# Kernel tuning notes

Measured on AMD Instinct MI355X. Metric: run time of the kernel, lower is better.

The kernel has to match this reference:

```python
"""One hybrid decoder layer (Hymba-style parallel head groups, DeepNorm post-LN).

Inputs: x (BATCH, SEQ, D_MODEL) float32 plus per-layer parameters stacked on a leading DEPTH axis.
Output: (BATCH, SEQ, D_MODEL).

Per layer:
  proj = x @ w_in + b_in   (single combined projection; columns partitioned among head groups)
  group A: LongNet-style dilated causal attention, mixture over (window, dilation) in
           {(128,1),(512,4),(2048,16)}; each pattern uses keys at distances 0, d, 2d, ..., window,
           gathered by stride; per-head outputs combined with weights = softmax denominators
  group B: causal sliding-window (128) grouped-query attention with learned per-head sinks
  both groups: rotary positions (theta 10000, full head dim) on q/k; per-group RMSNorm;
  concatenation over groups -> w_out
  x <- LayerNorm(alpha * x + mixer(x));  x <- LayerNorm(alpha * x + SwiGLU(x))
"""
import math
import jax, jax.numpy as jnp
from jax import lax
import numpy as np

D_MODEL = 2048
BATCH = 1
SEQ = 16384
DEPTH = 1

MIX_WIDTH = D_MODEL
A_HEAD_DIM = 128
A_WIDTH = MIX_WIDTH // 2
A_HEADS = A_WIDTH // A_HEAD_DIM
A_PATTERNS = ((128, 1), (512, 4), (2048, 16))
B_HEAD_DIM = 64
B_WIDTH = MIX_WIDTH - A_WIDTH
B_HEADS = B_WIDTH // B_HEAD_DIM
B_KV_HEADS = 2
B_GROUP = B_HEADS // B_KV_HEADS
B_KV_WIDTH = B_KV_HEADS * B_HEAD_DIM
B_WINDOW = 128
IN_WIDTH = 3 * A_WIDTH + B_WIDTH + 2 * B_KV_WIDTH
FF_MULTIPLE = 256
D_FF = ((8 * D_MODEL + 3 * FF_MULTIPLE - 1) // (3 * FF_MULTIPLE)) * FF_MULTIPLE
BLOCK = 128
ROPE_THETA = 10000.0
ALPHA = (2 * DEPTH) ** 0.25
BETA = (8 * DEPTH) ** -0.25
LN_EPS = 1e-5
RMS_EPS = 1e-6


def layer_norm(x, g, b):
    xf = x.astype(jnp.float32)
    mu = xf.mean(-1, keepdims=True)
    var = jnp.square(xf - mu).mean(-1, keepdims=True)
    return ((xf - mu) * lax.rsqrt(var + LN_EPS) * g + b).astype(x.dtype)


def rms_norm(x, g):
    xf = x.astype(jnp.float32)
    return xf * lax.rsqrt(jnp.square(xf).mean(-1, keepdims=True) + RMS_EPS) * g


def rope(x, pos):
    half = x.shape[-1] // 2
    inv_freq = ROPE_THETA ** (-jnp.arange(half, dtype=jnp.float32) / half)
    ang = pos.astype(jnp.float32)[:, None] * inv_freq[None, :]
    cos = jnp.cos(ang)[None, :, None, :]
    sin = jnp.sin(ang)[None, :, None, :]
    x1 = x[..., :half].astype(jnp.float32)
    x2 = x[..., half:].astype(jnp.float32)
    return jnp.concatenate([x1 * cos - x2 * sin, x2 * cos + x1 * sin], axis=-1).astype(x.dtype)


def banded_attention(q, k, v, max_dist):
    """Causal banded attention in blocks of BLOCK queries.
    q (N, L, KV, G, D); k, v (N, L, KV, D); L a multiple of BLOCK; max_dist <= BLOCK.
    Query at m attends keys at m - max_dist .. m. Returns (o, mx, l):
    o (N, L, KV, G, D) normalised by its own denominator, row max mx and denominator l (N, L, KV, G), f32."""
    N, L, KV, G, D = q.shape
    nb = L // BLOCK
    qb = (q * (1.0 / math.sqrt(D))).reshape(N, nb, BLOCK, KV, G, D)

    def with_prev(t):
        t = t.reshape(N, nb, BLOCK, KV, D)
        prev = jnp.pad(t, ((0, 0), (1, 0), (0, 0), (0, 0), (0, 0)))[:, :-1]
        return jnp.concatenate([prev, t], axis=2)

    kk = with_prev(k)
    vv = with_prev(v)
    s = jnp.einsum('nbqkgd,nbskd->nbkgqs', qb, kk, preferred_element_type=jnp.float32)
    qi = jnp.arange(BLOCK)[:, None]
    kj = jnp.arange(2 * BLOCK)[None, :]
    dist = qi + BLOCK - kj
    band = (dist >= 0) & (dist <= max_dist)
    key_pos = jnp.arange(nb)[:, None] * BLOCK + jnp.arange(2 * BLOCK)[None, :] - BLOCK
    valid = band[None, :, :] & (key_pos >= 0)[:, None, :]
    s = jnp.where(valid[None, :, None, None], s, -jnp.inf)
    mx = s.max(-1)
    p = jnp.exp(s - mx[..., None])
    l = p.sum(-1)
    o = jnp.einsum('nbkgqs,nbskd->nbqkgd', p, vv.astype(jnp.float32))
    mx = jnp.moveaxis(mx, -1, 2)
    l = jnp.moveaxis(l, -1, 2)
    o = o / l[..., None]
    return (o.reshape(N, L, KV, G, D), mx.reshape(N, L, KV, G), l.reshape(N, L, KV, G))


def dilated_mixture_attention(q, k, v):
    """LongNet mixture of dilations, causal. q, k, v (B, S, H, D) -> (B, S, H, D) f32.
    Pattern (w, d): keys at distances 0, d, ..., w from the query, gathered by stride d
    (position t = m*d + r lives in residue class r at index m), then a band of w/d+1 keys."""
    B, S, H, D = q.shape
    outs, maxes, dens = [], [], []
    for window, dil in A_PATTERNS:
        L = S // dil
        Lp = -(-L // BLOCK) * BLOCK

        def stride_gather(t):
            t = jnp.swapaxes(t.reshape(B, L, dil, H, D), 1, 2).reshape(B * dil, L, H, D)
            return jnp.pad(t, ((0, 0), (0, Lp - L), (0, 0), (0, 0)))

        def unstride(t):
            t = t[:, :L, :, 0]
            t = t.reshape((B, dil, L) + t.shape[2:])
            return jnp.swapaxes(t, 1, 2).reshape((B, S) + t.shape[3:])

        o, mx, l = banded_attention(stride_gather(q)[:, :, :, None], stride_gather(k),
                                    stride_gather(v), window // dil)
        outs.append(unstride(o))
        maxes.append(unstride(mx))
        dens.append(unstride(l))
    o = jnp.stack(outs)
    mx = jnp.stack(maxes)
    l = jnp.stack(dens)
    w = l * jnp.exp(mx - mx.max(0))
    return (w[..., None] * o).sum(0) / w.sum(0)[..., None]


def sink_window_attention(q, k, v, sinks):
    """Sliding-window GQA with per-head sinks. q (B,S,KV,G,D), k,v (B,S,KV,D), sinks (KV*G,)."""
    o, mx, l = banded_attention(q, k, v, B_WINDOW - 1)
    sink = sinks.astype(jnp.float32).reshape(B_KV_HEADS, B_GROUP)
    m_all = jnp.maximum(mx, sink)
    num = l * jnp.exp(mx - m_all)
    return o * (num / (num + jnp.exp(sink - m_all)))[..., None]


def token_mixer(x, w_in, b_in, sinks, g_mix_a, g_mix_b, w_out):
    B, S, _ = x.shape
    pos = jnp.arange(S)
    proj = jnp.einsum('bsd,de->bse', x, w_in) + b_in
    cuts = [A_WIDTH, 2 * A_WIDTH, 3 * A_WIDTH, 3 * A_WIDTH + B_WIDTH, 3 * A_WIDTH + B_WIDTH + B_KV_WIDTH]
    qa, ka, va, qb, kb, vb = jnp.split(proj, cuts, axis=-1)
    qa = rope(qa.reshape(B, S, A_HEADS, A_HEAD_DIM), pos)
    ka = rope(ka.reshape(B, S, A_HEADS, A_HEAD_DIM), pos)
    va = va.reshape(B, S, A_HEADS, A_HEAD_DIM)
    ya = dilated_mixture_attention(qa, ka, va).reshape(B, S, A_WIDTH)
    qb = rope(qb.reshape(B, S, B_HEADS, B_HEAD_DIM), pos).reshape(B, S, B_KV_HEADS, B_GROUP, B_HEAD_DIM)
    kb = rope(kb.reshape(B, S, B_KV_HEADS, B_HEAD_DIM), pos)
    vb = vb.reshape(B, S, B_KV_HEADS, B_HEAD_DIM)
    yb = sink_window_attention(qb, kb, vb, sinks).reshape(B, S, B_WIDTH)
    y = jnp.concatenate([rms_norm(ya, g_mix_a), rms_norm(yb, g_mix_b)], axis=-1).astype(x.dtype)
    return jnp.einsum('bse,ed->bsd', y, w_out)


def swiglu(x, w_up, w_down):
    gate, up = jnp.split(jnp.einsum('bsd,df->bsf', x, w_up), 2, axis=-1)
    return jnp.einsum('bsf,fd->bsd', jax.nn.silu(gate) * up, w_down)


def setup_inputs(seed: int = 0) -> dict:
    key = jax.random.key(seed)
    ks = jax.random.split(key, 14)
    f32 = jnp.float32
    x = jax.random.normal(ks[0], (BATCH, SEQ, D_MODEL), f32)
    col_scale = jnp.asarray(np.concatenate([
        np.ones(2 * A_WIDTH, np.float32), np.full(A_WIDTH, BETA, np.float32),
        np.ones(B_WIDTH + B_KV_WIDTH, np.float32), np.full(B_KV_WIDTH, BETA, np.float32)]))
    w_in = jax.random.normal(ks[1], (DEPTH, D_MODEL, IN_WIDTH), f32) * (D_MODEL ** -0.5) * col_scale
    b_in = 0.02 * jax.random.normal(ks[2], (DEPTH, IN_WIDTH), f32)
    sinks = 0.5 * jax.random.normal(ks[3], (DEPTH, B_HEADS), f32)
    g_mix_a = 1.0 + 0.02 * jax.random.normal(ks[4], (DEPTH, A_WIDTH), f32)
    g_mix_b = 1.0 + 0.02 * jax.random.normal(ks[5], (DEPTH, B_WIDTH), f32)
    w_out = jax.random.normal(ks[6], (DEPTH, MIX_WIDTH, D_MODEL), f32) * (MIX_WIDTH ** -0.5) * BETA
    ln1_g = 1.0 + 0.02 * jax.random.normal(ks[7], (DEPTH, D_MODEL), f32)
    ln1_b = 0.02 * jax.random.normal(ks[8], (DEPTH, D_MODEL), f32)
    w_up = jax.random.normal(ks[9], (DEPTH, D_MODEL, 2 * D_FF), f32) * (D_MODEL ** -0.5) * BETA
    w_down = jax.random.normal(ks[10], (DEPTH, D_FF, D_MODEL), f32) * (D_FF ** -0.5) * BETA
    ln2_g = 1.0 + 0.02 * jax.random.normal(ks[11], (DEPTH, D_MODEL), f32)
    ln2_b = 0.02 * jax.random.normal(ks[12], (DEPTH, D_MODEL), f32)
    return {"x": x, "w_in": w_in, "b_in": b_in, "sinks": sinks, "g_mix_a": g_mix_a,
            "g_mix_b": g_mix_b, "w_out": w_out, "ln1_g": ln1_g, "ln1_b": ln1_b,
            "w_up": w_up, "w_down": w_down, "ln2_g": ln2_g, "ln2_b": ln2_b}


def reference(x, w_in, b_in, sinks, g_mix_a, g_mix_b, w_out, ln1_g, ln1_b, w_up, w_down, ln2_g, ln2_b):
    for i in range(DEPTH):
        mix = token_mixer(x, w_in[i], b_in[i], sinks[i], g_mix_a[i], g_mix_b[i], w_out[i])
        x = layer_norm(ALPHA * x + mix, ln1_g[i], ln1_b[i])
        x = layer_norm(ALPHA * x + swiglu(x, w_up[i], w_down[i]), ln2_g[i], ln2_b[i])
    return x
```

## Files before the change

kernel.hip:

```cpp
#include <hip/hip_runtime.h>
#include <hip/hip_cooperative_groups.h>
#include <cstdio>
#include <cstdint>
#include <cmath>
namespace pg8 {
#define PG8_LAS __attribute__((address_space(3)))
typedef unsigned short bf16_t;
typedef short bf16x8 __attribute__((ext_vector_type(8)));
typedef float f32x4 __attribute__((ext_vector_type(4)));
typedef unsigned u32x4 __attribute__((ext_vector_type(4)));
constexpr int BM = 256, BK = 64, HALF = 128, HTB = HALF * BK * 2  , STAGE_BYTES = 8 * HTB, NXCD = 8, WGM = 8;

__host__ __device__ __forceinline__ int lds_byte(int r, int c) { const int st = (r >> 4) * 2 + (c >> 5), rr = r & 15, cc = c & 31, ob = rr * 64 + cc * 2; return st * 1024 + (ob ^ (((ob >> 9) & 1) << 5)); }
__host__ __device__ __forceinline__ void stage_rc(int b, int& R, int& C) { const int st = b / 1024, sb = b % 1024, swz = sb ^ (((sb >> 9) & 1) << 5); R = (st >> 1) * 16 + swz / 64; C = (st & 1) * 32 + (swz % 64) / 2; }
__host__ __device__ __forceinline__ int perm32(int rho) { const int n = rho >> 4, i = rho & 15; return 8 * (i >> 2) + 4 * n + (i & 3); }

struct Unit { int pm, pn; };
struct Gemm { const bf16_t* A; const bf16_t* Bt; int M, N, K; };

struct StaticOrder {
    int nM, nN, nwg, G, c;
    __host__ __device__ void init(int M, int N, int G_, int c_) { nM = M / BM; nN = N / BM; nwg = nM * nN; G = G_; c = c_; }
    __host__ __device__ bool next(int i, Unit& u) const {
        const long L = (long)i * G + c; if (L >= nwg) return false;
        int wgid = (int)L; { const int q = nwg / NXCD, r = nwg % NXCD, xcd = wgid % NXCD, off = wgid / NXCD; wgid = (xcd < r ? xcd * (q + 1) : r * (q + 1) + (xcd - r) * q) + off; }
        const int nig = WGM * nN, gid = wgid / nig, fm = gid * WGM, gsz = (nM - fm) < WGM ? (nM - fm) : WGM;
        u.pm = fm + ((wgid % nig) % gsz); u.pn = (wgid % nig) / gsz; return true;
    }
    __device__ __forceinline__ void a_ready(const Unit&) const {}
    __device__ __forceinline__ void done(const Unit&) const {}
};

__device__ __forceinline__ unsigned cvt_pk_bf16(float lo, float hi) { unsigned r; asm volatile("v_cvt_pk_bf16_f32 %0, %1, %2" : "=v"(r) : "v"(lo), "v"(hi)); return r; }
struct EpiBf16 {
    static constexpr bool PERM = true, AFTER_DRAIN = false;
    bf16_t* O; int ldc; const float* bias;
    __device__ __forceinline__ void operator()(const f32x4 (&acc)[2][2][4][2], const Unit& u, int wr, int wc, int fr, int fq) const {
        const int row0 = u.pm * BM + wr * 64 + fr; const int col0 = u.pn * BM + wc * 32 + 8 * fq;
        f32x4 bv[2][2];
#pragma unroll
        for (int bj = 0; bj < 2; ++bj)
#pragma unroll
            for (int n = 0; n < 2; ++n) bv[bj][n] = *(const f32x4*)(bias + col0 + bj * HALF + 4 * n);
#pragma unroll
        for (int ai = 0; ai < 2; ++ai)
#pragma unroll
            for (int m = 0; m < 4; ++m) { bf16_t* rowp = O + (size_t)(row0 + ai * HALF + m * 16) * ldc + col0;
#pragma unroll
                for (int bj = 0; bj < 2; ++bj) { const f32x4 v0 = acc[ai][bj][m][0] + bv[bj][0], v1 = acc[ai][bj][m][1] + bv[bj][1];
                    u32x4 w; w.x = cvt_pk_bf16(v0[0], v0[1]); w.y = cvt_pk_bf16(v0[2], v0[3]); w.z = cvt_pk_bf16(v1[0], v1[1]); w.w = cvt_pk_bf16(v1[2], v1[3]);
                    *(u32x4*)(rowp + bj * HALF) = w; } }
    }
};
struct EpiRes {
    static constexpr bool PERM = false, AFTER_DRAIN = false;
    const float* base; float* out; int ldc; float alpha;
    __device__ __forceinline__ void operator()(const f32x4 (&acc)[2][2][4][2], const Unit& u, int wr, int wc, int fr, int fq) const {
        const int col0 = u.pn * BM + wc * 32 + 4 * fq;
#pragma unroll
        for (int ai = 0; ai < 2; ++ai)
#pragma unroll
            for (int m = 0; m < 4; ++m) { const size_t off = (size_t)(u.pm * BM + ai * HALF + wr * 64 + m * 16 + fr) * ldc + col0;
#pragma unroll
                for (int bj = 0; bj < 2; ++bj)
#pragma unroll
                    for (int n = 0; n < 2; ++n) { const f32x4 bs = *(const f32x4*)(base + off + bj * HALF + n * 16);
                        *(f32x4*)(out + off + bj * HALF + n * 16) = bs * alpha + acc[ai][bj][m][n]; } }
    }
};
struct EpiSwiglu {
    static constexpr bool PERM = true, AFTER_DRAIN = false;
    bf16_t* O; int ldc;
    __device__ __forceinline__ void operator()(const f32x4 (&acc)[2][2][4][2], const Unit& u, int wr, int wc, int fr, int fq) const {
        const int row0 = u.pm * BM + wr * 64 + fr; const int col0 = u.pn * HALF + wc * 32 + 8 * fq;
#pragma unroll
        for (int ai = 0; ai < 2; ++ai)
#pragma unroll
            for (int m = 0; m < 4; ++m) { bf16_t* rowp = O + (size_t)(row0 + ai * HALF + m * 16) * ldc + col0;
                float hv[8];
#pragma unroll
                for (int n = 0; n < 2; ++n)
#pragma unroll
                    for (int i = 0; i < 4; ++i) { const float gt = acc[ai][0][m][n][i], up = acc[ai][1][m][n][i];
                        const float sg = __builtin_amdgcn_rcpf(1.0f + __builtin_amdgcn_exp2f(-1.44269504089f * gt));
                        hv[n * 4 + i] = gt * sg * up; }
                u32x4 w; w.x = cvt_pk_bf16(hv[0], hv[1]); w.y = cvt_pk_bf16(hv[2], hv[3]); w.z = cvt_pk_bf16(hv[4], hv[5]); w.w = cvt_pk_bf16(hv[6], hv[7]);
                *(u32x4*)rowp = w; }
    }
};

template <class Epi, class Sched, bool ALIGN_EPI = false, bool SP2 = false>
__device__ __forceinline__ void gemm_phase(PG8_LAS unsigned char* lds, const Gemm g, const Sched& S, const Epi& E) {
    const int tid = threadIdx.x, wid = __builtin_amdgcn_readfirstlane(tid >> 6), lane = tid & 63, wr = wid >> 2, wc = wid & 3, fr = lane & 15, fq = lane >> 4;
    const int K = g.K, nt = K / BK;
    unsigned voffA[2], voffB[2];
#pragma unroll
    for (int i = 0; i < 2; ++i) { int R, C; stage_rc(tid * 16 + i * 8192, R, C); const int Rb = Epi::PERM ? ((R & ~31) + perm32(R & 31)) : R;
        voffA[i] = (unsigned)(R * K + C) * 2u; voffB[i] = (unsigned)(Rb * K + C) * 2u; }
    const size_t kstep = (size_t)(BK * 2);
    const size_t hstep = (size_t)HALF * K * 2;
    const size_t tstep = 2 * hstep;
    const unsigned ldsw = (unsigned)wid * 1024u;
    const int aoff = lds_byte(wr * 64 + fr, fq * 8), boff = lds_byte(wc * 32 + fr, fq * 8);
#define PG8_SA(b, h) (((b) * 2 + (h)) * HTB)
#define PG8_SB(b, h) ((4 + (b) * 2 + (h)) * HTB)
#define PG8_STAGE(bufoff, gbase, voff) do { _Pragma("unroll") for (int _i = 0; _i < 2; ++_i) \
        __builtin_amdgcn_global_load_lds((const unsigned*)((const char*)(gbase) + (voff)[_i]), (PG8_LAS unsigned*)(lds + (bufoff) + ldsw + _i * 8192), 16, 0, 0); } while (0)
#define PG8_LDA(dst, b, h) do { _Pragma("unroll") for (int m = 0; m < 4; ++m) _Pragma("unroll") for (int k = 0; k < 2; ++k) dst[m][k] = *(const PG8_LAS bf16x8*)(lds + PG8_SA(b, h) + aoff + m * 2048 + k * 1024); } while (0)
#define PG8_LDB(dst, b, h) do { _Pragma("unroll") for (int n = 0; n < 2; ++n) _Pragma("unroll") for (int k = 0; k < 2; ++k) dst[n][k] = *(const PG8_LAS bf16x8*)(lds + PG8_SB(b, h) + boff + n * 2048 + k * 1024); } while (0)
#define PG8_MMA(ai, bj, At, Bt) do { __builtin_amdgcn_s_setprio(1); _Pragma("unroll") for (int m = 0; m < 4; ++m) _Pragma("unroll") for (int n = 0; n < 2; ++n) _Pragma("unroll") for (int k = 0; k < 2; ++k) \
        acc[ai][bj][m][n] = __builtin_amdgcn_mfma_f32_16x16x32_bf16(Bt[n][k], At[m][k], acc[ai][bj][m][n], 0, 0, 0); __builtin_amdgcn_s_setprio(0); } while (0)
#define PG8_WAIT_V(n) asm volatile("s_waitcnt vmcnt(" #n ")" ::: "memory")
#define PG8_WAIT_L(n) asm volatile("s_waitcnt lgkmcnt(" #n ")" ::: "memory")
#define PG8_BAR __builtin_amdgcn_s_barrier()
#define PG8_SCHED __builtin_amdgcn_sched_barrier(0)
    Unit cur, nxt; int ui = 0;
    if (!S.next(0, cur)) return;
    f32x4 acc[2][2][4][2];
#pragma unroll
    for (int a = 0; a < 2; ++a)
#pragma unroll
        for (int b = 0; b < 2; ++b)
#pragma unroll
            for (int m = 0; m < 4; ++m)
#pragma unroll
                for (int n = 0; n < 2; ++n) acc[a][b][m][n] = (f32x4){0.f, 0.f, 0.f, 0.f};
    bf16x8 At[4][2], B0[2][2], B1[2][2];
    const char* cA = (const char*)g.A + (size_t)cur.pm * tstep; const char* cB = (const char*)g.Bt + (size_t)cur.pn * tstep;
    S.a_ready(cur);
    if constexpr (SP2) {
        PG8_STAGE(PG8_SB(0, 0), cB, voffB); PG8_STAGE(PG8_SB(0, 1), cB + hstep, voffB); PG8_STAGE(PG8_SA(0, 0), cA, voffA); PG8_STAGE(PG8_SA(0, 1), cA + hstep, voffA);
        if (wr == 1) PG8_BAR;
        PG8_WAIT_V(2); PG8_BAR;
        PG8_STAGE(PG8_SB(1, 0), cB + kstep, voffB); PG8_STAGE(PG8_SA(1, 0), cA + kstep, voffA); PG8_STAGE(PG8_SB(1, 1), cB + hstep + kstep, voffB);
        PG8_WAIT_V(6); PG8_BAR;
    } else {
        PG8_STAGE(PG8_SB(0, 0), cB, voffB); PG8_STAGE(PG8_SA(0, 0), cA, voffA); PG8_STAGE(PG8_SB(0, 1), cB + hstep, voffB); PG8_STAGE(PG8_SA(0, 1), cA + hstep, voffA);
        if (wr == 1) PG8_BAR;
        PG8_WAIT_V(4); PG8_BAR;
        PG8_STAGE(PG8_SB(1, 0), cB + kstep, voffB); PG8_STAGE(PG8_SA(1, 0), cA + kstep, voffA); PG8_STAGE(PG8_SB(1, 1), cB + hstep + kstep, voffB);
        PG8_WAIT_V(6); PG8_BAR;
    }
    for (;;) {
        const bool has_next = S.next(ui + 1, nxt);
        const char* nA = has_next ? (const char*)g.A + (size_t)nxt.pm * tstep : cA; const char* nB = has_next ? (const char*)g.Bt + (size_t)nxt.pn * tstep : cB;
        for (int t = 0; t < nt; t += 2) {
            const bool last = (t == nt - 2);
            const char* a1 = cA + (size_t)(t + 1) * kstep;
            const char* a2 = last ? nA : cA + (size_t)(t + 2) * kstep; const char* b2 = last ? nB : cB + (size_t)(t + 2) * kstep;
            const char* a3 = a2 + kstep; const char* b3 = b2 + kstep;
            if (last && has_next) S.a_ready(nxt);
            if constexpr (SP2) {
            PG8_LDB(B0, 0, 0); PG8_LDB(B1, 0, 1); PG8_SCHED; PG8_LDA(At, 0, 0); PG8_STAGE(PG8_SA(1, 1), a1 + hstep, voffA);
            PG8_WAIT_V(8); PG8_WAIT_L(0); PG8_BAR; PG8_MMA(0, 0, At, B0); PG8_MMA(0, 1, At, B1); PG8_BAR; PG8_SCHED;
            PG8_LDA(At, 0, 1); PG8_STAGE(PG8_SB(0, 0), b2, voffB); PG8_STAGE(PG8_SB(0, 1), b2 + hstep, voffB); PG8_STAGE(PG8_SA(0, 0), a2, voffA);
            PG8_WAIT_V(8); PG8_WAIT_L(0); PG8_BAR; PG8_MMA(1, 0, At, B0); PG8_MMA(1, 1, At, B1); PG8_BAR; PG8_SCHED;
            PG8_LDB(B0, 1, 0); PG8_LDB(B1, 1, 1); PG8_SCHED; PG8_LDA(At, 1, 0); PG8_STAGE(PG8_SA(0, 1), a2 + hstep, voffA);
            PG8_WAIT_V(8); PG8_WAIT_L(0); PG8_BAR; PG8_MMA(0, 0, At, B0); PG8_MMA(0, 1, At, B1); PG8_BAR; PG8_SCHED;
            PG8_LDA(At, 1, 1); PG8_STAGE(PG8_SB(1, 0), b3, voffB); PG8_STAGE(PG8_SB(1, 1), b3 + hstep, voffB); PG8_STAGE(PG8_SA(1, 0), a3, voffA);
            PG8_WAIT_V(8); PG8_WAIT_L(0); PG8_BAR; PG8_MMA(1, 0, At, B0); PG8_MMA(1, 1, At, B1); PG8_BAR; PG8_SCHED;
            } else {
            PG8_LDB(B0, 0, 0); PG8_SCHED; PG8_LDA(At, 0, 0); PG8_STAGE(PG8_SA(1, 1), a1 + hstep, voffA);
            PG8_WAIT_L(8); PG8_BAR; PG8_WAIT_L(0); PG8_MMA(0, 0, At, B0); PG8_BAR; PG8_SCHED;
            PG8_LDB(B1, 0, 1); PG8_STAGE(PG8_SB(0, 0), b2, voffB);
            PG8_BAR; PG8_WAIT_L(0); PG8_MMA(0, 1, At, B1); PG8_BAR;
            PG8_LDA(At, 0, 1); PG8_STAGE(PG8_SA(0, 0), a2, voffA);
            PG8_BAR; PG8_WAIT_L(0); PG8_MMA(1, 0, At, B0); PG8_BAR; PG8_SCHED;
            PG8_STAGE(PG8_SB(0, 1), b2 + hstep, voffB);
            PG8_WAIT_V(6); PG8_BAR; PG8_MMA(1, 1, At, B1); PG8_BAR;
            PG8_LDB(B0, 1, 0); PG8_SCHED; PG8_LDA(At, 1, 0); PG8_STAGE(PG8_SA(0, 1), a2 + hstep, voffA);
            PG8_WAIT_L(8); PG8_BAR; PG8_WAIT_L(0); PG8_MMA(0, 0, At, B0); PG8_BAR; PG8_SCHED;
            PG8_LDB(B1, 1, 1); PG8_STAGE(PG8_SB(1, 0), b3, voffB);
            PG8_BAR; PG8_WAIT_L(0); PG8_MMA(0, 1, At, B1); PG8_BAR;
            PG8_LDA(At, 1, 1); PG8_STAGE(PG8_SA(1, 0), a3, voffA);
            PG8_BAR; PG8_WAIT_L(0); PG8_MMA(1, 0, At, B0); PG8_BAR; PG8_SCHED;
            PG8_STAGE(PG8_SB(1, 1), b3 + hstep, voffB);
            PG8_WAIT_V(6); PG8_BAR; PG8_MMA(1, 1, At, B1); PG8_BAR;
            }
        }
        if constexpr (ALIGN_EPI) { if (wr == 0) PG8_BAR; }
        if constexpr (!Epi::AFTER_DRAIN) { E(acc, cur, wr, wc, fr, fq); S.done(cur); }
        if (!has_next) break;
#pragma unroll
        for (int a = 0; a < 2; ++a)
#pragma unroll
            for (int b = 0; b < 2; ++b)
#pragma unroll
                for (int m = 0; m < 4; ++m)
#pragma unroll
                    for (int n = 0; n < 2; ++n) acc[a][b][m][n] = (f32x4){0.f, 0.f, 0.f, 0.f};
        cur = nxt; cA = nA; cB = nB; ++ui;
        if constexpr (ALIGN_EPI) { if (wr == 1) PG8_BAR; }
    }
    PG8_WAIT_V(0);
    if constexpr (!ALIGN_EPI) { if (wr == 0) PG8_BAR; }
    PG8_BAR;
    if constexpr (Epi::AFTER_DRAIN) { E.fused(acc, cur, wr, wc, fr, fq, lds, wid, lane); S.done(cur); }
#undef PG8_SA
#undef PG8_SB
#undef PG8_STAGE
#undef PG8_LDA
#undef PG8_LDB
#undef PG8_MMA
#undef PG8_WAIT_V
#undef PG8_WAIT_L
#undef PG8_BAR
#undef PG8_SCHED
}
}

namespace cg = cooperative_groups;
#define GAS __attribute__((address_space(1)))
#define LAS __attribute__((address_space(3)))
typedef unsigned short bf16;
typedef unsigned v4u __attribute__((ext_vector_type(4)));
typedef unsigned v2u __attribute__((ext_vector_type(2)));
typedef float f32x4 __attribute__((ext_vector_type(4)));
typedef short bf16x8 __attribute__((ext_vector_type(8)));
typedef short s16x4 __attribute__((ext_vector_type(4)));

constexpr int NWAVES = 8, NTHREADS = NWAVES * 64;
constexpr int S = 16384, DM = 2048, INW = 4352, DFF = 5632, NUP = 2 * DFF;
constexpr int QA_OFF = 0, KA_OFF = 1024, VA_OFF = 2048, QB_OFF = 3072, KB_OFF = 4096, VB_OFF = 4224;
constexpr float ALPHA = 1.189207115002721f;
constexpr float LN_EPS = 1e-5f, RMS_EPS = 1e-6f;
constexpr int LDS_BYTES = 147456;

constexpr size_t MiB = 1u << 20;
constexpr size_t WS_SSQ = 0;
constexpr size_t WS_COSA = 1 * MiB, WS_SINA = 5 * MiB, WS_COSB = 9 * MiB, WS_SINB = 11 * MiB;
constexpr size_t WS_WI = 16 * MiB, WS_WO = 33 * MiB, WS_WU = 41 * MiB, WS_WD = 85 * MiB;
constexpr size_t WS_XB = 108 * MiB;
constexpr size_t WS_PROJ = 172 * MiB;
constexpr size_t WS_Y = 308 * MiB;
constexpr size_t WS_H = 172 * MiB;
constexpr size_t WS_END = 372 * MiB;
static_assert(WS_WI + (size_t)INW * DM * 2 <= WS_WO && WS_WO + (size_t)DM * DM * 2 <= WS_WU && WS_WU + (size_t)NUP * DM * 2 <= WS_WD && WS_WD + (size_t)DM * DFF * 2 <= WS_XB, "ws map (weights)");
static_assert(WS_XB + (size_t)S * DM * 2 <= WS_PROJ && WS_PROJ + (size_t)S * INW * 2 <= WS_Y && WS_Y + (size_t)S * DM * 2 <= WS_END && WS_H + (size_t)S * DFF * 2 <= WS_END, "ws map (activations)");

__device__ __forceinline__ unsigned f2bf(float f) { unsigned u = __builtin_bit_cast(unsigned, f); return (u + 0x7fffu + ((u >> 16) & 1u)) >> 16; }
__device__ __forceinline__ unsigned pk2(float lo, float hi) { return f2bf(lo) | (f2bf(hi) << 16); }
__device__ __forceinline__ float bflo(unsigned w) { return __builtin_bit_cast(float, w << 16); }
__device__ __forceinline__ float bfhi(unsigned w) { return __builtin_bit_cast(float, w & 0xffff0000u); }
#define LDS_WAIT() asm volatile("s_waitcnt lgkmcnt(0)" ::: "memory")

__device__ __forceinline__ float wave_sum(float v) {
#pragma unroll
    for (int o = 1; o < 64; o <<= 1) v += __shfl_xor(v, o);
    return v;
}

__device__ __forceinline__ void p0_transpose_item(const float* W, int K, int N, bf16* WT, int k0, int n0, int drow0, LAS float* scr, int lane) {
#pragma unroll 8
    for (int i = 0; i < 32; ++i) { const int kk = 2 * i + (lane >> 5); scr[kk * 33 + (lane & 31)] = W[(size_t)(k0 + kk) * N + n0 + (lane & 31)]; }
    LDS_WAIT(); asm volatile("" ::: "memory");
    const int c = lane & 7;
#pragma unroll
    for (int j = 0; j < 4; ++j) { const int n = (lane >> 3) + 8 * j; const LAS float* s = scr + (8 * c) * 33 + n;
        v4u o; o.x = pk2(s[0 * 33], s[1 * 33]); o.y = pk2(s[2 * 33], s[3 * 33]); o.z = pk2(s[4 * 33], s[5 * 33]); o.w = pk2(s[6 * 33], s[7 * 33]);
        *(v4u*)(WT + (size_t)(drow0 + n) * K + k0 + 8 * c) = o; }
    LDS_WAIT(); asm volatile("" ::: "memory");
}

struct Args { const float* in[13]; float* out; unsigned char* ws; };

__device__ __forceinline__ void phase_prologue(const Args& a, LAS unsigned char* lds, int gw, int NGW, int lane, int wave) {
    unsigned char* ws = a.ws;
    LAS float* scr = (LAS float*)(lds + wave * 16384);
    const float* w_in = a.in[1]; const float* w_out = a.in[6]; const float* w_up = a.in[9]; const float* w_down = a.in[10];
    bf16* Wi = (bf16*)(ws + WS_WI); bf16* Wo = (bf16*)(ws + WS_WO); bf16* Wu = (bf16*)(ws + WS_WU); bf16* Wd = (bf16*)(ws + WS_WD);
    constexpr int I_IN = (DM / 64) * (INW / 32), I_OUT = (DM / 64) * (DM / 32), I_UP = (DM / 64) * (NUP / 32), I_DN = (DFF / 64) * (DM / 32);
    constexpr int NITEMS = I_IN + I_OUT + I_UP + I_DN;
    for (int it = gw; it < NITEMS; it += NGW) {
        int r = it;
        if (r < I_IN) { const int nb = INW / 32, kb = r / nb, n0 = (r % nb) * 32; p0_transpose_item(w_in, DM, INW, Wi, kb * 64, n0, n0, scr, lane); continue; } r -= I_IN;
        if (r < I_OUT) { const int nb = DM / 32, kb = r / nb, n0 = (r % nb) * 32; p0_transpose_item(w_out, DM, DM, Wo, kb * 64, n0, n0, scr, lane); continue; } r -= I_OUT;
        if (r < I_UP) { const int nb = NUP / 32, kb = r / nb, n0 = (r % nb) * 32; const int half = n0 / DFF, rem = n0 % DFF;
            p0_transpose_item(w_up, DM, NUP, Wu, kb * 64, n0, 256 * (rem / 128) + 128 * half + (rem % 128), scr, lane); continue; } r -= I_UP;
        { const int nb = DM / 32, kb = r / nb, n0 = (r % nb) * 32; p0_transpose_item(w_down, DFF, DM, Wd, kb * 64, n0, n0, scr, lane); }
    }
    const int gt = gw * 64 + lane, NGT = NGW * 64;
    { const f32x4* x4 = (const f32x4*)a.in[0]; v4u* xb = (v4u*)(ws + WS_XB);
      for (int i = gt; i < S * DM / 8; i += NGT) { const f32x4 p = x4[2 * i], q = x4[2 * i + 1]; v4u o; o.x = pk2(p[0], p[1]); o.y = pk2(p[2], p[3]); o.z = pk2(q[0], q[1]); o.w = pk2(q[2], q[3]); xb[i] = o; } }
    { float* cA = (float*)(ws + WS_COSA); float* sA = (float*)(ws + WS_SINA); float* cB = (float*)(ws + WS_COSB); float* sB = (float*)(ws + WS_SINB);
      for (int i = gt; i < S * 96; i += NGT) { const int pos = i / 96, j = i % 96; const bool isA = j < 64; const int jj = isA ? j : j - 64;
          const double e = -(double)jj * (isA ? (13.287712379549449 / 64.0) : (13.287712379549449 / 32.0));
          const double inv = exp2(e); double turns = (double)pos * inv * 0.15915494309189535; turns -= floor(turns);
          const float fr = (float)turns; const float cv = __builtin_amdgcn_cosf(fr), sv = __builtin_amdgcn_sinf(fr);
          if (isA) { cA[pos * 64 + jj] = cv; sA[pos * 64 + jj] = sv; } else { cB[pos * 32 + jj] = cv; sB[pos * 32 + jj] = sv; } } }
    { float* ssq = (float*)(ws + WS_SSQ); for (int i = gt; i < S * 2; i += NGT) ssq[i] = 0.f; }
}

__device__ __forceinline__ void phase_rope(const Args& a, int gt, int NGT) {
    unsigned char* ws = a.ws; bf16* proj = (bf16*)(ws + WS_PROJ);
    const float* cA = (const float*)(ws + WS_COSA); const float* sA = (const float*)(ws + WS_SINA); const float* cB = (const float*)(ws + WS_COSB); const float* sB = (const float*)(ws + WS_SINB);
    for (int it = gt; it < S * 200; it += NGT) {
        const int pos = it / 200, i = it % 200; int col, pcol; const float *ct, *st;
        if (i < 128) { col = (i >> 3) * 128 + (i & 7) * 8; pcol = col + 64; ct = cA + pos * 64 + (i & 7) * 8; st = sA + pos * 64 + (i & 7) * 8; }
        else { const int j = i - 128; col = QB_OFF + (j >> 2) * 64 + (j & 3) * 8; pcol = col + 32; ct = cB + pos * 32 + (j & 3) * 8; st = sB + pos * 32 + (j & 3) * 8; }
        v4u* p1 = (v4u*)(proj + (size_t)pos * INW + col); v4u* p2 = (v4u*)(proj + (size_t)pos * INW + pcol);
        const v4u u1 = *p1, u2 = *p2; const f32x4 c0 = *(const f32x4*)ct, c1 = *(const f32x4*)(ct + 4), s0 = *(const f32x4*)st, s1 = *(const f32x4*)(st + 4);
        v4u o1, o2;
#pragma unroll
        for (int e = 0; e < 4; ++e) { const float xa = bflo(u1[e]), xb = bfhi(u1[e]), ya = bflo(u2[e]), yb = bfhi(u2[e]);
            const float ca = e < 2 ? c0[2 * e] : c1[2 * e - 4], cb = e < 2 ? c0[2 * e + 1] : c1[2 * e - 3], sa = e < 2 ? s0[2 * e] : s1[2 * e - 4], sb = e < 2 ? s0[2 * e + 1] : s1[2 * e - 3];
            o1[e] = pk2(xa * ca - ya * sa, xb * cb - yb * sb); o2[e] = pk2(ya * ca + xa * sa, yb * cb + xb * sb); }
        *p1 = o1; *p2 = o2;
    }
}

namespace att {
constexpr int VROW = 288, KROW = 272, VBUF = 32 * VROW, KBUF = 32 * KROW, WBUF = VBUF + KBUF;
__device__ __forceinline__ s16x4 vtr(const LAS unsigned char* p) { typedef short v4i16_t __attribute__((ext_vector_type(4)));
    return __builtin_bit_cast(s16x4, __builtin_amdgcn_ds_read_tr16_b64_v4i16((LAS v4i16_t*)p)); }
__device__ __forceinline__ unsigned cvtpk(float lo, float hi) { unsigned r; asm volatile("v_cvt_pk_bf16_f32 %0, %1, %2" : "=v"(r) : "v"(lo), "v"(hi)); return r; }

template <int D> struct KVS { bf16x8 k[D / 16]; bf16x8 v[D / 16]; };

template <int D>
__device__ __forceinline__ void load_kv(KVS<D>& t, const bf16* kcol, const bf16* vcol, int kbase, int dil, int b, int lane) {
    constexpr int CPR = D / 8;
#pragma unroll
    for (int i = 0; i < D / 16; ++i) { const int n = lane + 64 * i, row = n / CPR, ch = n % CPR; int kp = kbase + dil * (32 * b + row); kp = kp < 0 ? 0 : (kp > S - 1 ? S - 1 : kp);
        const size_t ro = (size_t)kp * INW + 8 * ch; t.k[i] = *(const bf16x8*)(kcol + ro); t.v[i] = *(const bf16x8*)(vcol + ro); }
}

template <int D>
__device__ __forceinline__ void span(f32x4 (&o)[D / 16], float& m, float& l, const bf16x8 (&qf)[D / 32], const bf16* kcol, const bf16* vcol,
                                     int kbase, int dil, int nblk, int tqrel, int maxdist, float sc, LAS unsigned char* kl, LAS unsigned char* vl, int lane) {
    const int c = lane & 15, g = lane >> 4, q4 = (lane & 15) >> 2, p4 = lane & 3;
    constexpr int CPR = D / 8;
    KVS<D> st;
    load_kv<D>(st, kcol, vcol, kbase, dil, 0, lane);
    for (int b = 0; b < nblk; ++b) {
#pragma unroll
        for (int i = 0; i < D / 16; ++i) { const int n = lane + 64 * i, row = n / CPR, ch = n % CPR; *(LAS bf16x8*)(kl + row * KROW + ch * 16) = st.k[i]; *(LAS bf16x8*)(vl + row * VROW + ch * 16) = st.v[i]; }
        if (b + 1 < nblk) load_kv<D>(st, kcol, vcol, kbase, dil, b + 1, lane);
        f32x4 a0 = {0.f, 0.f, 0.f, 0.f}, a1 = {0.f, 0.f, 0.f, 0.f};
#pragma unroll
        for (int ks = 0; ks < D / 32; ++ks) { const bf16x8 k0 = *(const LAS bf16x8*)(kl + c * KROW + 64 * ks + 16 * g), k1 = *(const LAS bf16x8*)(kl + (16 + c) * KROW + 64 * ks + 16 * g);
            a0 = __builtin_amdgcn_mfma_f32_16x16x32_bf16(k0, qf[ks], a0, 0, 0, 0); a1 = __builtin_amdgcn_mfma_f32_16x16x32_bf16(k1, qf[ks], a1, 0, 0, 0); }
        float s[8];
#pragma unroll
        for (int e = 0; e < 8; ++e) { const int jj = 32 * b + 16 * (e >> 2) + 4 * g + (e & 3); const int dist = tqrel - dil * jj; const bool ok = ((unsigned)dist <= (unsigned)maxdist) && (kbase + dil * jj >= 0);
            const float v = (e < 4 ? a0[e & 3] : a1[e & 3]) * sc; s[e] = ok ? v : -INFINITY; }
        float ml = fmaxf(fmaxf(fmaxf(s[0], s[1]), fmaxf(s[2], s[3])), fmaxf(fmaxf(s[4], s[5]), fmaxf(s[6], s[7])));
        ml = fmaxf(ml, __shfl_xor(ml, 16)); ml = fmaxf(ml, __shfl_xor(ml, 32));
        const float mn = fmaxf(m, ml); const float ms = (mn == -INFINITY) ? 0.f : mn;
        const float alpha = __builtin_amdgcn_exp2f(m - ms);
        float p[8], ps = 0.f;
#pragma unroll
        for (int e = 0; e < 8; ++e) { p[e] = __builtin_amdgcn_exp2f(s[e] - ms); ps += p[e]; }
        l = l * alpha + ps; m = mn;
#pragma unroll
        for (int nt = 0; nt < D / 16; ++nt) o[nt] = o[nt] * alpha;
        v4u pw; pw.x = cvtpk(p[0], p[1]); pw.y = cvtpk(p[2], p[3]); pw.z = cvtpk(p[4], p[5]); pw.w = cvtpk(p[6], p[7]);
        const bf16x8 pf = __builtin_bit_cast(bf16x8, pw);
#pragma unroll
        for (int nt = 0; nt < D / 16; ++nt) {
            const s16x4 r1 = vtr(vl + (4 * g + q4) * VROW + (16 * nt + 4 * p4) * 2), r2 = vtr(vl + (16 + 4 * g + q4) * VROW + (16 * nt + 4 * p4) * 2);
            bf16x8 vf; vf[0] = r1[0]; vf[1] = r1[1]; vf[2] = r1[2]; vf[3] = r1[3]; vf[4] = r2[0]; vf[5] = r2[1]; vf[6] = r2[2]; vf[7] = r2[3];
            o[nt] = __builtin_amdgcn_mfma_f32_16x16x32_bf16(vf, pf, o[nt], 0, 0, 0);
        }
    }
}

template <int D>
__device__ __forceinline__ void finish(const f32x4 (&o)[D / 16], float ltot, bf16* yrow  , float* ssqp, int lane) {
    const float inv = 1.0f / ltot; float sq = 0.f;
#pragma unroll
    for (int nt = 0; nt < D / 16; ++nt) { const f32x4 v = o[nt] * inv; sq += (v[0] * v[0] + v[1] * v[1]) + (v[2] * v[2] + v[3] * v[3]);
        v2u w; w.x = cvtpk(v[0], v[1]); w.y = cvtpk(v[2], v[3]); *(v2u*)(yrow + 16 * nt) = w; }
    sq += __shfl_xor(sq, 16); sq += __shfl_xor(sq, 32);
    if ((lane >> 4) == 0) atomicAdd(ssqp, sq);
}
}

__device__ __forceinline__ void phase_attention(const Args& a, LAS unsigned char* lds, int gw, int NGW, int lane, int wave) {
    unsigned char* ws = a.ws; const bf16* proj = (const bf16*)(ws + WS_PROJ); bf16* Y = (bf16*)(ws + WS_Y); float* ssq = (float*)(ws + WS_SSQ);
    const float* sinks = a.in[3];
    LAS unsigned char* vl = lds + wave * att::WBUF; LAS unsigned char* kl = vl + att::VBUF;
    const int c = lane & 15, g = lane >> 4;
    const int G_ = NGW / NWAVES; const bool xa = (G_ % 8) == 0; const int wpx = xa ? (G_ / 8) * NWAVES : NGW;
    const int ti0 = xa ? ((int)(blockIdx.x >> 3) * NWAVES + wave) : gw; const int nti = xa ? 1024 : 8 * 1024;
    for (int ti = ti0; ti < nti; ti += wpx) {
        const int t = xa ? (((int)blockIdx.x & 7) << 10) + ti : ti;
        const int r = t & 15, mb = (t >> 4) & 63, h = t >> 10; const int t0 = r + 256 * mb, tq = t0 + 16 * c;
        bf16x8 qf[4];
#pragma unroll
        for (int ks = 0; ks < 4; ++ks) qf[ks] = *(const bf16x8*)(proj + (size_t)tq * INW + QA_OFF + h * 128 + 32 * ks + 8 * g);
        f32x4 o[8];
#pragma unroll
        for (int nt = 0; nt < 8; ++nt) o[nt] = (f32x4){0.f, 0.f, 0.f, 0.f};
        float m = -INFINITY, l = 0.f;
        const bf16* kcol = proj + KA_OFF + h * 128; const bf16* vcol = proj + VA_OFF + h * 128;
        const float sc = 1.44269504089f * 0.08838834764831845f;
        att::span<128>(o, m, l, qf, kcol, vcol, t0 - 128, 1, 12, 16 * c + 128, 128, sc, kl, vl, lane);
        att::span<128>(o, m, l, qf, kcol, vcol, t0 - 512, 4, 6, 16 * c + 512, 512, sc, kl, vl, lane);
        att::span<128>(o, m, l, qf, kcol, vcol, t0 - 2048, 16, 5, 16 * c + 2048, 2048, sc, kl, vl, lane);
        float lt = l; lt += __shfl_xor(lt, 16); lt += __shfl_xor(lt, 32);
        att::finish<128>(o, lt, Y + (size_t)tq * DM + h * 128 + 4 * g, ssq + 2 * tq, lane);
    }
    for (int t = gw; t < 16 * 1024; t += NGW) {
        const int hl = t & 7, pb = (t >> 3) & 1023, kvh = t >> 13, hq = kvh * 8 + hl; const int tq = 16 * pb + c;
        bf16x8 qf[2];
#pragma unroll
        for (int ks = 0; ks < 2; ++ks) qf[ks] = *(const bf16x8*)(proj + (size_t)tq * INW + QB_OFF + hq * 64 + 32 * ks + 8 * g);
        f32x4 o[4];
#pragma unroll
        for (int nt = 0; nt < 4; ++nt) o[nt] = (f32x4){0.f, 0.f, 0.f, 0.f};
        float m = -INFINITY, l = 0.f;
        const bf16* kcol = proj + KB_OFF + kvh * 64; const bf16* vcol = proj + VB_OFF + kvh * 64;
        att::span<64>(o, m, l, qf, kcol, vcol, 16 * pb - 128, 1, 5, c + 128, 127, 1.44269504089f * 0.125f, kl, vl, lane);
        float lt = l; lt += __shfl_xor(lt, 16); lt += __shfl_xor(lt, 32);
        lt += __builtin_amdgcn_exp2f(sinks[hq] * 1.44269504089f - m);
        att::finish<64>(o, lt, Y + (size_t)tq * DM + 1024 + hq * 64 + 4 * g, ssq + 2 * tq + 1, lane);
    }
}

__device__ __forceinline__ void phase_rms(const Args& a, int gt, int NGT) {
    unsigned char* ws = a.ws; v4u* Y = (v4u*)(ws + WS_Y); const float* ssq = (const float*)(ws + WS_SSQ);
    const float* ga = a.in[4]; const float* gb = a.in[5];
    for (int i = gt; i < S * DM / 8; i += NGT) { const int pos = i >> 8, c8 = (i & 255) * 8; const int grp = c8 >> 10;
        const float rs = 1.0f / sqrtf(ssq[2 * pos + grp] * (1.0f / 1024.0f) + RMS_EPS);
        const float* gp = grp ? gb + (c8 - 1024) : ga + c8; const f32x4 g0 = *(const f32x4*)gp, g1 = *(const f32x4*)(gp + 4);
        const v4u u = Y[i]; v4u o;
        o.x = pk2(bflo(u.x) * rs * g0[0], bfhi(u.x) * rs * g0[1]); o.y = pk2(bflo(u.y) * rs * g0[2], bfhi(u.y) * rs * g0[3]);
        o.z = pk2(bflo(u.z) * rs * g1[0], bfhi(u.z) * rs * g1[1]); o.w = pk2(bflo(u.w) * rs * g1[2], bfhi(u.w) * rs * g1[3]);
        Y[i] = o; }
}

__device__ __forceinline__ void phase_ln(float* buf, const float* gam, const float* bet, bf16* xb, int gw, int NGW, int lane) {
    for (int row = gw; row < S; row += NGW) {
        f32x4* xr = (f32x4*)(buf + (size_t)row * DM) + lane;
        f32x4 v[8]; float s = 0.f;
#pragma unroll
        for (int j = 0; j < 8; ++j) { v[j] = xr[64 * j]; s += (v[j][0] + v[j][1]) + (v[j][2] + v[j][3]); }
        const float mean = wave_sum(s) * (1.f / DM); float s2 = 0.f;
#pragma unroll
        for (int j = 0; j < 8; ++j) { v[j] = v[j] - mean; s2 += (v[j][0] * v[j][0] + v[j][1] * v[j][1]) + (v[j][2] * v[j][2] + v[j][3] * v[j][3]); }
        const float rstd = 1.f / sqrtf(wave_sum(s2) * (1.f / DM) + LN_EPS);
#pragma unroll
        for (int j = 0; j < 8; ++j) { const f32x4 gg = *((const f32x4*)gam + lane + 64 * j), bb = *((const f32x4*)bet + lane + 64 * j);
            const f32x4 ov = v[j] * rstd * gg + bb; xr[64 * j] = ov;
            if (xb) { v2u w; w.x = pk2(ov[0], ov[1]); w.y = pk2(ov[2], ov[3]); *((v2u*)(xb + (size_t)row * DM) + lane + 64 * j) = w; } }
    }
}

__global__ void __launch_bounds__(NTHREADS, 2) hymba_fwd(Args args) {
    extern __shared__ __attribute__((aligned(16))) unsigned char lds_raw[];
    LAS unsigned char* lds = (LAS unsigned char*)lds_raw;
    cg::grid_group grid = cg::this_grid();
    const int tid = threadIdx.x, lane = tid & 63, wave = __builtin_amdgcn_readfirstlane(tid >> 6);
    const int G = gridDim.x, gw = blockIdx.x * NWAVES + wave, NGW = G * NWAVES, gt = blockIdx.x * NTHREADS + tid, NGT = G * NTHREADS;
    unsigned char* ws = args.ws;
    bf16* Wi = (bf16*)(ws + WS_WI); bf16* Wo = (bf16*)(ws + WS_WO); bf16* Wu = (bf16*)(ws + WS_WU); bf16* Wd = (bf16*)(ws + WS_WD);
    bf16* XB = (bf16*)(ws + WS_XB); bf16* PROJ = (bf16*)(ws + WS_PROJ); bf16* Y = (bf16*)(ws + WS_Y); bf16* H = (bf16*)(ws + WS_H);

    phase_prologue(args, lds, gw, NGW, lane, wave);
    grid.sync();
    {
        pg8::Gemm g{XB, Wi, S, INW, DM}; pg8::StaticOrder So; So.init(S, INW, G, (int)blockIdx.x);
        pg8::EpiBf16 E{PROJ, INW, args.in[2]};
        pg8::gemm_phase<pg8::EpiBf16, pg8::StaticOrder, true, true>(lds, g, So, E);
    }
    grid.sync();
    phase_rope(args, gt, NGT);
    grid.sync();
    phase_attention(args, lds, gw, NGW, lane, wave);
    grid.sync();
    phase_rms(args, gt, NGT);
    grid.sync();
    {
        pg8::Gemm g{Y, Wo, S, DM, DM}; pg8::StaticOrder So; So.init(S, DM, G, (int)blockIdx.x);
        pg8::EpiRes E{args.in[0], args.out, DM, ALPHA};
        pg8::gemm_phase<pg8::EpiRes, pg8::StaticOrder, true, true>(lds, g, So, E);
    }
    grid.sync();
    phase_ln(args.out, args.in[7], args.in[8], XB, gw, NGW, lane);
    grid.sync();
    {
        pg8::Gemm g{XB, Wu, S, NUP, DM}; pg8::StaticOrder So; So.init(S, NUP, G, (int)blockIdx.x);
        pg8::EpiSwiglu E{H, DFF};
        pg8::gemm_phase<pg8::EpiSwiglu, pg8::StaticOrder, true, true>(lds, g, So, E);
    }
    grid.sync();
    {
        pg8::Gemm g{H, Wd, S, DM, DFF}; pg8::StaticOrder So; So.init(S, DM, G, (int)blockIdx.x);
        pg8::EpiRes E{args.out, args.out, DM, ALPHA};
        pg8::gemm_phase<pg8::EpiRes, pg8::StaticOrder, true, true>(lds, g, So, E);
    }
    grid.sync();
    phase_ln(args.out, args.in[11], args.in[12], nullptr, gw, NGW, lane);
}

extern "C" void kernel_launch(void* const* d_in, const int* in_sizes, int n_in, void* d_out, int out_size, void* d_ws, size_t ws_size, hipStream_t stream) {
    static int grid = 0;
    if (grid == 0) {
        if (n_in != 13 || in_sizes[0] != S * DM || out_size != S * DM || ws_size < WS_END) { fprintf(stderr, "kernel_launch: unexpected shapes (n_in %d, in0 %d, out %d, ws %zu)\n", n_in, n_in > 0 ? in_sizes[0] : -1, out_size, ws_size); grid = -1; return; }
        int dev = 0, cus = 0, per_cu = 0;
        if (hipGetDevice(&dev) != hipSuccess || hipDeviceGetAttribute(&cus, hipDeviceAttributeMultiprocessorCount, dev) != hipSuccess) { grid = -1; return; }
        if (hipFuncSetAttribute((const void*)hymba_fwd, hipFuncAttributeMaxDynamicSharedMemorySize, LDS_BYTES) != hipSuccess) { fprintf(stderr, "kernel_launch: hipFuncSetAttribute failed\n"); grid = -1; return; }
        if (hipOccupancyMaxActiveBlocksPerMultiprocessor(&per_cu, (const void*)hymba_fwd, NTHREADS, LDS_BYTES) != hipSuccess || per_cu < 1) { fprintf(stderr, "kernel_launch: occupancy query gave %d\n", per_cu); per_cu = 1; }
        (void)hipGetLastError();
        grid = cus * per_cu;
    }
    if (grid < 0) return;
    Args a{};
    for (int i = 0; i < 13; ++i) a.in[i] = (const float*)d_in[i];
    a.out = (float*)d_out; a.ws = (unsigned char*)d_ws;
    void* kargs[] = {&a};
    hipError_t e = hipLaunchCooperativeKernel((const void*)hymba_fwd, dim3(grid), dim3(NTHREADS), kargs, LDS_BYTES, stream);
    if (e != hipSuccess) fprintf(stderr, "cooperative launch failed: %s (grid %d)\n", hipGetErrorString(e), grid);
}
```

Baseline: 2.038 ms.

## Fuse RoPE into input-projection epilogue and RMSNorm into output-projection GEMM

RoPE is now applied inside the input-projection GEMM epilogue. To make that possible, the w_in columns are permuted during the weight transpose so that each lane holds matching rotary pairs. The per-group RMSNorm is removed as a separate pass: its gains are folded into w_out at transpose time, and the per-row scales come from the stored sum of squares. The two groups' scales are applied as a mid-loop accumulator rescale plus a final epilogue multiply. This drops two grid-wide syncs and two full passes over the projection and attention output. The cost is more complex epilogues, extra cos/sin loads per tile, and reliance on the attention phase filling ssq correctly.

```diff
diff --git a/kernel.hip b/kernel.hip
--- a/kernel.hip
+++ b/kernel.hip
@@ -32,28 +32,33 @@
 };
 
 __device__ __forceinline__ unsigned cvt_pk_bf16(float lo, float hi) { unsigned r; asm volatile("v_cvt_pk_bf16_f32 %0, %1, %2" : "=v"(r) : "v"(lo), "v"(hi)); return r; }
-struct EpiBf16 {
-    static constexpr bool PERM = true, AFTER_DRAIN = false;
-    bf16_t* O; int ldc; const float* bias;
+struct EpiProj {
+    static constexpr bool PERM = true, AFTER_DRAIN = false, HAS_MID = false;
+    bf16_t* O; int ldc; const float* bias; const float *cosA, *sinA, *cosB, *sinB;
+    __device__ __forceinline__ void mid(f32x4 (&)[2][2][4][2], const Unit&, int, int) const {}
     __device__ __forceinline__ void operator()(const f32x4 (&acc)[2][2][4][2], const Unit& u, int wr, int wc, int fr, int fq) const {
-        const int row0 = u.pm * BM + wr * 64 + fr; const int col0 = u.pn * BM + wc * 32 + 8 * fq;
-        f32x4 bv[2][2];
-#pragma unroll
-        for (int bj = 0; bj < 2; ++bj)
-#pragma unroll
-            for (int n = 0; n < 2; ++n) bv[bj][n] = *(const f32x4*)(bias + col0 + bj * HALF + 4 * n);
-#pragma unroll
-        for (int ai = 0; ai < 2; ++ai)
-#pragma unroll
-            for (int m = 0; m < 4; ++m) { bf16_t* rowp = O + (size_t)(row0 + ai * HALF + m * 16) * ldc + col0;
-#pragma unroll
-                for (int bj = 0; bj < 2; ++bj) { const f32x4 v0 = acc[ai][bj][m][0] + bv[bj][0], v1 = acc[ai][bj][m][1] + bv[bj][1];
-                    u32x4 w; w.x = cvt_pk_bf16(v0[0], v0[1]); w.y = cvt_pk_bf16(v0[2], v0[3]); w.z = cvt_pk_bf16(v1[0], v1[1]); w.w = cvt_pk_bf16(v1[2], v1[3]);
-                    *(u32x4*)(rowp + bj * HALF) = w; } }
+        typedef unsigned u32x2 __attribute__((ext_vector_type(2)));
+        const int row0 = u.pm * BM + wr * 64 + fr;
+#pragma unroll
+        for (int bj = 0; bj < 2; ++bj) {
+            const int colt = u.pn * BM + bj * HALF; int l0, l1, tst = 0, toff = 0; const float *ct = nullptr, *st = nullptr;
+            if (colt < 2048) { const int jj = 4 * wc + fq; l0 = colt + 4 * jj; l1 = l0 + 64; ct = cosA; st = sinA; tst = 64; toff = 4 * jj; }
+            else if (colt >= 3072 && colt < 4224) { const int jj = 4 * (wc & 1) + fq; l0 = colt + (wc >> 1) * 64 + 4 * jj; l1 = l0 + 32; ct = cosB; st = sinB; tst = 32; toff = 4 * jj; }
+            else { l0 = colt + wc * 32 + 8 * fq; l1 = l0 + 4; }
+            const f32x4 b0 = *(const f32x4*)(bias + l0), b1 = *(const f32x4*)(bias + l1);
+#pragma unroll
+            for (int ai = 0; ai < 2; ++ai)
+#pragma unroll
+                for (int m = 0; m < 4; ++m) { const int row = row0 + ai * HALF + m * 16; const f32x4 v0 = acc[ai][bj][m][0] + b0, v1 = acc[ai][bj][m][1] + b1; f32x4 o0 = v0, o1 = v1;
+                    if (ct) { const f32x4 cv = *(const f32x4*)(ct + (size_t)row * tst + toff), sv = *(const f32x4*)(st + (size_t)row * tst + toff); o0 = v0 * cv - v1 * sv; o1 = v1 * cv + v0 * sv; }
+                    bf16_t* rowp = O + (size_t)row * ldc; u32x2 w0, w1; w0.x = cvt_pk_bf16(o0[0], o0[1]); w0.y = cvt_pk_bf16(o0[2], o0[3]); w1.x = cvt_pk_bf16(o1[0], o1[1]); w1.y = cvt_pk_bf16(o1[2], o1[3]);
+                    *(u32x2*)(rowp + l0) = w0; *(u32x2*)(rowp + l1) = w1; }
+        }
     }
 };
 struct EpiRes {
-    static constexpr bool PERM = false, AFTER_DRAIN = false;
+    static constexpr bool PERM = false, AFTER_DRAIN = false, HAS_MID = false;
+    __device__ __forceinline__ void mid(f32x4 (&)[2][2][4][2], const Unit&, int, int) const {}
     const float* base; float* out; int ldc; float alpha;
     __device__ __forceinline__ void operator()(const f32x4 (&acc)[2][2][4][2], const Unit& u, int wr, int wc, int fr, int fq) const {
         const int col0 = u.pn * BM + wc * 32 + 4 * fq;
@@ -68,8 +73,38 @@
                         *(f32x4*)(out + off + bj * HALF + n * 16) = bs * alpha + acc[ai][bj][m][n]; } }
     }
 };
+struct EpiResRms {
+    static constexpr bool PERM = false, AFTER_DRAIN = false, HAS_MID = true;
+    const float* base; float* out; int ldc; float alpha; const float* ssq; int mid_t; float inv_n, eps;
+    __device__ __forceinline__ void mid(f32x4 (&acc)[2][2][4][2], const Unit& u, int wr, int fr) const {
+#pragma unroll
+        for (int ai = 0; ai < 2; ++ai)
+#pragma unroll
+            for (int m = 0; m < 4; ++m) { const int row = u.pm * BM + ai * HALF + wr * 64 + m * 16 + fr; const float sa = ssq[2 * row], sb = ssq[2 * row + 1];
+                const float ratio = __builtin_amdgcn_sqrtf((sb * inv_n + eps) * __builtin_amdgcn_rcpf(sa * inv_n + eps));
+                asm volatile("" ::: "memory");
+#pragma unroll
+                for (int bj = 0; bj < 2; ++bj)
+#pragma unroll
+                    for (int n = 0; n < 2; ++n) acc[ai][bj][m][n] = acc[ai][bj][m][n] * ratio; }
+    }
+    __device__ __forceinline__ void operator()(const f32x4 (&acc)[2][2][4][2], const Unit& u, int wr, int wc, int fr, int fq) const {
+        const int col0 = u.pn * BM + wc * 32 + 4 * fq;
+#pragma unroll
+        for (int ai = 0; ai < 2; ++ai)
+#pragma unroll
+            for (int m = 0; m < 4; ++m) { const int row = u.pm * BM + ai * HALF + wr * 64 + m * 16 + fr; const size_t off = (size_t)row * ldc + col0;
+                const float rb = __builtin_amdgcn_rsqf(ssq[2 * row + 1] * inv_n + eps);
+#pragma unroll
+                for (int bj = 0; bj < 2; ++bj)
+#pragma unroll
+                    for (int n = 0; n < 2; ++n) { const f32x4 bs = *(const f32x4*)(base + off + bj * HALF + n * 16);
+                        *(f32x4*)(out + off + bj * HALF + n * 16) = bs * alpha + acc[ai][bj][m][n] * rb; } }
+    }
+};
 struct EpiSwiglu {
-    static constexpr bool PERM = true, AFTER_DRAIN = false;
+    static constexpr bool PERM = true, AFTER_DRAIN = false, HAS_MID = false;
+    __device__ __forceinline__ void mid(f32x4 (&)[2][2][4][2], const Unit&, int, int) const {}
     bf16_t* O; int ldc;
     __device__ __forceinline__ void operator()(const f32x4 (&acc)[2][2][4][2], const Unit& u, int wr, int wc, int fr, int fq) const {
         const int row0 = u.pm * BM + wr * 64 + fr; const int col0 = u.pn * HALF + wc * 32 + 8 * fq;
@@ -91,7 +126,8 @@
 
 template <class Epi, class Sched, bool ALIGN_EPI = false, bool SP2 = false>
 __device__ __forceinline__ void gemm_phase(PG8_LAS unsigned char* lds, const Gemm g, const Sched& S, const Epi& E) {
-    const int tid = threadIdx.x, wid = __builtin_amdgcn_readfirstlane(tid >> 6), lane = tid & 63, wr = wid >> 2, wc = wid & 3, fr = lane & 15, fq = lane >> 4;
+    int tid_ = threadIdx.x; asm volatile("" : "+v"(tid_));
+    const int tid = tid_, wid = __builtin_amdgcn_readfirstlane(tid >> 6), lane = tid & 63, wr = wid >> 2, wc = wid & 3, fr = lane & 15, fq = lane >> 4;
     const int K = g.K, nt = K / BK;
     unsigned voffA[2], voffB[2];
 #pragma unroll
@@ -150,6 +186,7 @@
             const char* a2 = last ? nA : cA + (size_t)(t + 2) * kstep; const char* b2 = last ? nB : cB + (size_t)(t + 2) * kstep;
             const char* a3 = a2 + kstep; const char* b3 = b2 + kstep;
             if (last && has_next) S.a_ready(nxt);
+            if constexpr (Epi::HAS_MID) { if (t == E.mid_t) E.mid(acc, cur, wr, fr); }
             if constexpr (SP2) {
             PG8_LDB(B0, 0, 0); PG8_LDB(B1, 0, 1); PG8_SCHED; PG8_LDA(At, 0, 0); PG8_STAGE(PG8_SA(1, 1), a1 + hstep, voffA);
             PG8_WAIT_V(8); PG8_WAIT_L(0); PG8_BAR; PG8_MMA(0, 0, At, B0); PG8_MMA(0, 1, At, B1); PG8_BAR; PG8_SCHED;
@@ -250,15 +287,15 @@
     return v;
 }
 
-__device__ __forceinline__ void p0_transpose_item(const float* W, int K, int N, bf16* WT, int k0, int n0, int drow0, LAS float* scr, int lane) {
+__device__ __forceinline__ void p0_transpose_item(const float* W, int K, int N, bf16* WT, int k0, int n0, int drow0, bool perm, const float* gk, LAS float* scr, int lane) {
 #pragma unroll 8
-    for (int i = 0; i < 32; ++i) { const int kk = 2 * i + (lane >> 5); scr[kk * 33 + (lane & 31)] = W[(size_t)(k0 + kk) * N + n0 + (lane & 31)]; }
+    for (int i = 0; i < 32; ++i) { const int kk = 2 * i + (lane >> 5); float w = W[(size_t)(k0 + kk) * N + n0 + (lane & 31)]; if (gk) w *= gk[k0 + kk]; scr[kk * 33 + (lane & 31)] = w; }
     LDS_WAIT(); asm volatile("" ::: "memory");
     const int c = lane & 7;
 #pragma unroll
-    for (int j = 0; j < 4; ++j) { const int n = (lane >> 3) + 8 * j; const LAS float* s = scr + (8 * c) * 33 + n;
+    for (int j = 0; j < 4; ++j) { const int n = (lane >> 3) + 8 * j; const LAS float* s = scr + (8 * c) * 33 + n; const int dr = drow0 + (perm ? 8 * (n >> 2) + (n & 3) : n);
         v4u o; o.x = pk2(s[0 * 33], s[1 * 33]); o.y = pk2(s[2 * 33], s[3 * 33]); o.z = pk2(s[4 * 33], s[5 * 33]); o.w = pk2(s[6 * 33], s[7 * 33]);
-        *(v4u*)(WT + (size_t)(drow0 + n) * K + k0 + 8 * c) = o; }
+        *(v4u*)(WT + (size_t)dr * K + k0 + 8 * c) = o; }
     LDS_WAIT(); asm volatile("" ::: "memory");
 }
 
@@ -273,11 +310,14 @@
     constexpr int NITEMS = I_IN + I_OUT + I_UP + I_DN;
     for (int it = gw; it < NITEMS; it += NGW) {
         int r = it;
-        if (r < I_IN) { const int nb = INW / 32, kb = r / nb, n0 = (r % nb) * 32; p0_transpose_item(w_in, DM, INW, Wi, kb * 64, n0, n0, scr, lane); continue; } r -= I_IN;
-        if (r < I_OUT) { const int nb = DM / 32, kb = r / nb, n0 = (r % nb) * 32; p0_transpose_item(w_out, DM, DM, Wo, kb * 64, n0, n0, scr, lane); continue; } r -= I_OUT;
+        if (r < I_IN) { const int nb = INW / 32, kb = r / nb, n0 = (r % nb) * 32; int dr = n0; bool pm = false;
+            if (n0 < 2048) { const int d0 = n0 & 127; dr = (n0 & ~127) + 2 * (d0 & 63) + 4 * (d0 >> 6); pm = true; }
+            else if (n0 >= QB_OFF && n0 < VB_OFF) { const int d0 = n0 & 63; dr = (n0 & ~63) + 4 * (d0 >> 5); pm = true; }
+            p0_transpose_item(w_in, DM, INW, Wi, kb * 64, n0, dr, pm, nullptr, scr, lane); continue; } r -= I_IN;
+        if (r < I_OUT) { const int nb = DM / 32, kb = r / nb, n0 = (r % nb) * 32; p0_transpose_item(w_out, DM, DM, Wo, kb * 64, n0, n0, false, (kb * 64 < 1024) ? a.in[4] : a.in[5] - 1024, scr, lane); continue; } r -= I_OUT;
         if (r < I_UP) { const int nb = NUP / 32, kb = r / nb, n0 = (r % nb) * 32; const int half = n0 / DFF, rem = n0 % DFF;
-            p0_transpose_item(w_up, DM, NUP, Wu, kb * 64, n0, 256 * (rem / 128) + 128 * half + (rem % 128), scr, lane); continue; } r -= I_UP;
-        { const int nb = DM / 32, kb = r / nb, n0 = (r % nb) * 32; p0_transpose_item(w_down, DFF, DM, Wd, kb * 64, n0, n0, scr, lane); }
+            p0_transpose_item(w_up, DM, NUP, Wu, kb * 64, n0, 256 * (rem / 128) + 128 * half + (rem % 128), false, nullptr, scr, lane); continue; } r -= I_UP;
+        { const int nb = DM / 32, kb = r / nb, n0 = (r % nb) * 32; p0_transpose_item(w_down, DFF, DM, Wd, kb * 64, n0, n0, false, nullptr, scr, lane); }
     }
     const int gt = gw * 64 + lane, NGT = NGW * 64;
     { const f32x4* x4 = (const f32x4*)a.in[0]; v4u* xb = (v4u*)(ws + WS_XB);
@@ -461,20 +501,16 @@
     grid.sync();
     {
         pg8::Gemm g{XB, Wi, S, INW, DM}; pg8::StaticOrder So; So.init(S, INW, G, (int)blockIdx.x);
-        pg8::EpiBf16 E{PROJ, INW, args.in[2]};
-        pg8::gemm_phase<pg8::EpiBf16, pg8::StaticOrder, true, true>(lds, g, So, E);
-    }
-    grid.sync();
-    phase_rope(args, gt, NGT);
+        pg8::EpiProj E{PROJ, INW, args.in[2], (const float*)(ws + WS_COSA), (const float*)(ws + WS_SINA), (const float*)(ws + WS_COSB), (const float*)(ws + WS_SINB)};
+        pg8::gemm_phase<pg8::EpiProj, pg8::StaticOrder, true, true>(lds, g, So, E);
+    }
     grid.sync();
     phase_attention(args, lds, gw, NGW, lane, wave);
-    grid.sync();
-    phase_rms(args, gt, NGT);
     grid.sync();
     {
         pg8::Gemm g{Y, Wo, S, DM, DM}; pg8::StaticOrder So; So.init(S, DM, G, (int)blockIdx.x);
-        pg8::EpiRes E{args.in[0], args.out, DM, ALPHA};
-        pg8::gemm_phase<pg8::EpiRes, pg8::StaticOrder, true, true>(lds, g, So, E);
+        pg8::EpiResRms E{args.in[0], args.out, DM, ALPHA, (const float*)(ws + WS_SSQ), 16, 1.0f / 1024.0f, RMS_EPS};
+        pg8::gemm_phase<pg8::EpiResRms, pg8::StaticOrder, true, true>(lds, g, So, E);
     }
     grid.sync();
     phase_ln(args.out, args.in[7], args.in[8], XB, gw, NGW, lane);
```

Result: faster. 1.969 ms (-3.4%).
